# Kernel optimization log

Hardware: AMD Instinct MI355X
Metric: run time of the kernel (lower is better)

Reference implementation:

```python
"""One inference step of a 2-layer hybrid decoder trunk with Hymba-style parallel head groups.

Each layer: sandwich RMSNorm around (i) a token-mixing sub-layer whose single combined input
projection feeds four parallel mixers (multi-scale causal pooling | Conformer convolution module |
chunked causal spatial-gating MLP | short gated convolution), concatenated into one output
projection, and (ii) a dense squared-ReLU MLP. Prompt and sample requests share all weights.

Inputs:
  x_prompt    (BATCH, SEQ, D_MODEL)          positions 0..SEQ-1 (new sequences)
  x_sample    (DEC_BATCH, DEC_SEQ, D_MODEL)  positions PAST_LEN..PAST_LEN+DEC_SEQ-1
  state_pool  (DEPTH, DEC_BATCH, POOL_BUF, GROUP_WIDTH)       last 15 pooling-mixer input rows
  state_conv  (DEPTH, DEC_BATCH, CONV_WIDTH-1, GROUP_WIDTH)   last 30 GLU outputs (depthwise conv input)
  state_short (DEPTH, DEC_BATCH, SHORT_WIDTH-1, GROUP_WIDTH)  last 2 gated rows C*h (short conv input)
  weights with a leading DEPTH axis.
Returns the tuple
  (y_prompt (BATCH, SEQ, D_MODEL),
   y_sample (DEC_BATCH, DEC_SEQ, D_MODEL),
   new_pool_prompt  (DEPTH, BATCH, 15, 256),      new_pool_sample  (DEPTH, DEC_BATCH, 15, 256),
   new_conv_prompt  (DEPTH, BATCH, 30, 256),      new_conv_sample  (DEPTH, DEC_BATCH, 30, 256),
   new_short_prompt (DEPTH, BATCH, 2, 256),       new_short_sample (DEPTH, DEC_BATCH, 2, 256),
   chunk_v_sample   (DEPTH, DEC_BATCH, DEC_SEQ, 256))  normalised v rows opening the new 128-chunk
"""
import jax, jax.numpy as jnp
from jax import lax

D_MODEL = 1024
BATCH = 8
SEQ = 2048
DEPTH = 2
DEC_BATCH = 128
DEC_SEQ = 4
PAST_LEN = 16384

MIX_WIDTH = D_MODEL
N_MIXERS = 4
GROUP_WIDTH = MIX_WIDTH // N_MIXERS
N_SUB = 4
SUB_DIM = GROUP_WIDTH // N_SUB
POOL_WINDOWS = (2, 4, 8, 16)
POOL_BUF = max(POOL_WINDOWS) - 1
CONV_WIDTH = 31
SHORT_WIDTH = 3
CHUNK = 128
D_FF = 4 * D_MODEL
EPS = 1e-6
IN_WIDTH = GROUP_WIDTH * (1 + 2 + 2 + 3)


def rms_norm(x, g):
    xf = x.astype(jnp.float32)
    y = xf * lax.rsqrt(jnp.mean(xf * xf, axis=-1, keepdims=True) + EPS)
    return (y * g.astype(jnp.float32)).astype(x.dtype)


def layer_norm(x, g, b):
    xf = x.astype(jnp.float32)
    mu = jnp.mean(xf, axis=-1, keepdims=True)
    xc = xf - mu
    var = jnp.mean(xc * xc, axis=-1, keepdims=True)
    y = xc * lax.rsqrt(var + EPS) * g.astype(jnp.float32) + b.astype(jnp.float32)
    return y.astype(x.dtype)


def causal_depthwise_conv(x, buf, w):
    """x (B,T,C), buf (B,K-1,C) previous inputs, w (K,C); y[t] = sum_k w[k] * in[t-K+1+k]."""
    ext = jnp.concatenate([buf.astype(x.dtype), x], axis=1)
    k = w.shape[0]
    y = lax.conv_general_dilated(ext, w.astype(ext.dtype)[:, None, :], window_strides=(1,),
                                 padding="VALID", dimension_numbers=("NWC", "WIO", "NWC"),
                                 feature_group_count=x.shape[-1])
    return y, ext[:, ext.shape[1] - (k - 1):]


def pool_mixer(a, buf, pos0, w_pool, scale):
    """Multi-scale trailing mean pooling minus identity, per-group linear map, per-channel scale.
    a (B,T,256), buf (B,15,256), w_pool (4,64,64), scale (256,)."""
    bn, t, _ = a.shape
    p = POOL_BUF
    ext = jnp.concatenate([buf.astype(jnp.float32), a.astype(jnp.float32)], axis=1)
    cs = jnp.concatenate([jnp.zeros((bn, 1, GROUP_WIDTH), jnp.float32),
                          jnp.cumsum(ext, axis=1)], axis=1)
    pos = pos0 + jnp.arange(t)
    cur = ext[:, p:]
    outs = []
    for gi, w in enumerate(POOL_WINDOWS):
        sl = slice(gi * SUB_DIM, (gi + 1) * SUB_DIM)
        win_sum = cs[:, p + 1:p + 1 + t, sl] - cs[:, p + 1 - w:p + 1 - w + t, sl]
        cnt = jnp.minimum(w, pos + 1).astype(jnp.float32)[None, :, None]
        outs.append(win_sum / cnt - cur[..., sl])
    d = jnp.stack(outs, axis=2)
    y = jnp.einsum("btgc,gcd->btgd", d, w_pool.astype(jnp.float32)).reshape(bn, t, GROUP_WIDTH)
    y = y * scale.astype(jnp.float32)
    return y.astype(a.dtype), ext[:, ext.shape[1] - p:].astype(a.dtype)


def conformer_conv(z, buf, conv_w, conv_b, ln_g, ln_b):
    """GLU -> causal depthwise conv (31) -> per-head LayerNorm -> swish. z (B,T,512)."""
    p, gate = jnp.split(z, 2, axis=-1)
    g = p * jax.nn.sigmoid(gate)
    c, new_buf = causal_depthwise_conv(g, buf, conv_w)
    c = c + conv_b
    bn, t, _ = c.shape
    c = layer_norm(c.reshape(bn, t, N_SUB, SUB_DIM), ln_g.reshape(N_SUB, SUB_DIM),
                   ln_b.reshape(N_SUB, SUB_DIM))
    return jax.nn.silu(c).reshape(bn, t, GROUP_WIDTH), new_buf


def chunk_spatial_gating(z, ln_g, ln_b, w_s, b_s):
    """u * (W_s v + b) within 128-aligned chunks, W_s lower-triangular per head. z (B,T,512).
    The first local row is a chunk start (positions 0 and PAST_LEN are multiples of CHUNK)."""
    bn, t, _ = z.shape
    u, v = jnp.split(z, 2, axis=-1)
    v = layer_norm(v.reshape(bn, t, N_SUB, SUB_DIM), ln_g.reshape(N_SUB, SUB_DIM),
                   ln_b.reshape(N_SUB, SUB_DIM))
    n_chunks = -(-t // CHUNK)
    pad = n_chunks * CHUNK - t
    vp = jnp.pad(v, ((0, 0), (0, pad), (0, 0), (0, 0))).reshape(bn, n_chunks, CHUNK, N_SUB, SUB_DIM)
    mask = jnp.tril(jnp.ones((CHUNK, CHUNK), dtype=bool))
    w_causal = jnp.where(mask[None], w_s, jnp.zeros((), w_s.dtype))
    s = jnp.einsum("hts,bnshd->bnthd", w_causal, vp) + jnp.transpose(b_s)[None, None, :, :, None]
    s = s.reshape(bn, n_chunks * CHUNK, N_SUB, SUB_DIM)[:, :t].reshape(bn, t, GROUP_WIDTH)
    return u * s, v.reshape(bn, t, GROUP_WIDTH)


def short_gated_conv(z, buf, w):
    """B * conv3(C * h), z (B,T,768) = [B | C | h]."""
    bg, cg, h = jnp.split(z, 3, axis=-1)
    c, new_buf = causal_depthwise_conv(cg * h, buf, w)
    return bg * c, new_buf


def decoder_layer(x, pos0, pool_buf, conv_buf, short_buf, g_mix_pre, g_mix_post, g_ffn_pre,
                  g_ffn_post, w_in, w_out, w_pool, pool_scale, conv_w, conv_b, conv_ln_g,
                  conv_ln_b, sgu_ln_g, sgu_ln_b, sgu_w, sgu_b, short_w, w_up, w_down):
    gw = GROUP_WIDTH
    h = rms_norm(x, g_mix_pre)
    z = h @ w_in
    y_a, nb_pool = pool_mixer(z[..., :gw], pool_buf, pos0, w_pool, pool_scale)
    y_b, nb_conv = conformer_conv(z[..., gw:3 * gw], conv_buf, conv_w, conv_b, conv_ln_g, conv_ln_b)
    y_c, v_rows = chunk_spatial_gating(z[..., 3 * gw:5 * gw], sgu_ln_g, sgu_ln_b, sgu_w, sgu_b)
    y_d, nb_short = short_gated_conv(z[..., 5 * gw:], short_buf, short_w)
    o = jnp.concatenate([y_a, y_b, y_c, y_d], axis=-1) @ w_out
    x = x + rms_norm(o, g_mix_post)
    f = rms_norm(x, g_ffn_pre)
    f = jnp.square(jax.nn.relu(f @ w_up)) @ w_down
    x = x + rms_norm(f, g_ffn_post)
    return x, nb_pool, nb_conv, nb_short, v_rows


def setup_inputs(seed: int = 0) -> dict:
    key = jax.random.key(seed)
    ks = jax.random.split(key, 24)

    def nrm(k, shape, scale):
        return jax.random.normal(k, shape, jnp.float32) * scale

    return {
        "x_prompt": nrm(ks[0], (BATCH, SEQ, D_MODEL), 1.0),
        "x_sample": nrm(ks[1], (DEC_BATCH, DEC_SEQ, D_MODEL), 1.0),
        "state_pool": nrm(ks[2], (DEPTH, DEC_BATCH, POOL_BUF, GROUP_WIDTH), 1.0),
        "state_conv": nrm(ks[3], (DEPTH, DEC_BATCH, CONV_WIDTH - 1, GROUP_WIDTH), 0.5),
        "state_short": nrm(ks[4], (DEPTH, DEC_BATCH, SHORT_WIDTH - 1, GROUP_WIDTH), 1.0),
        "norm_mix_pre": 1.0 + nrm(ks[5], (DEPTH, D_MODEL), 0.1),
        "norm_mix_post": 1.0 + nrm(ks[6], (DEPTH, D_MODEL), 0.1),
        "norm_ffn_pre": 1.0 + nrm(ks[7], (DEPTH, D_MODEL), 0.1),
        "norm_ffn_post": 1.0 + nrm(ks[8], (DEPTH, D_MODEL), 0.1),
        "w_in": nrm(ks[9], (DEPTH, D_MODEL, IN_WIDTH), D_MODEL ** -0.5),
        "w_out": nrm(ks[10], (DEPTH, MIX_WIDTH, D_MODEL), MIX_WIDTH ** -0.5),
        "w_pool": nrm(ks[11], (DEPTH, N_SUB, SUB_DIM, SUB_DIM), SUB_DIM ** -0.5),
        "pool_scale": 1.0 + nrm(ks[12], (DEPTH, GROUP_WIDTH), 0.1),
        "conv_w": nrm(ks[13], (DEPTH, CONV_WIDTH, GROUP_WIDTH), CONV_WIDTH ** -0.5),
        "conv_b": nrm(ks[14], (DEPTH, GROUP_WIDTH), 0.01),
        "conv_ln_g": 1.0 + nrm(ks[15], (DEPTH, GROUP_WIDTH), 0.1),
        "conv_ln_b": nrm(ks[16], (DEPTH, GROUP_WIDTH), 0.01),
        "sgu_ln_g": 1.0 + nrm(ks[17], (DEPTH, GROUP_WIDTH), 0.1),
        "sgu_ln_b": nrm(ks[18], (DEPTH, GROUP_WIDTH), 0.01),
        "sgu_w": nrm(ks[19], (DEPTH, N_SUB, CHUNK, CHUNK), CHUNK ** -0.5),
        "sgu_b": 1.0 + nrm(ks[20], (DEPTH, N_SUB, CHUNK), 0.1),
        "short_w": nrm(ks[21], (DEPTH, SHORT_WIDTH, GROUP_WIDTH), SHORT_WIDTH ** -0.5),
        "w_ffn_up": nrm(ks[22], (DEPTH, D_MODEL, D_FF), D_MODEL ** -0.5),
        "w_ffn_down": nrm(ks[23], (DEPTH, D_FF, D_MODEL), D_FF ** -0.5),
    }


def reference(x_prompt, x_sample, state_pool, state_conv, state_short, norm_mix_pre,
              norm_mix_post, norm_ffn_pre, norm_ffn_post, w_in, w_out, w_pool, pool_scale,
              conv_w, conv_b, conv_ln_g, conv_ln_b, sgu_ln_g, sgu_ln_b, sgu_w, sgu_b, short_w,
              w_ffn_up, w_ffn_down):
    bp = x_prompt.shape[0]
    yp = x_prompt
    ys = x_sample
    pool_p, pool_s, conv_p, conv_s, short_p, short_s, v_s = [], [], [], [], [], [], []
    for l in range(DEPTH):
        params = (norm_mix_pre[l], norm_mix_post[l], norm_ffn_pre[l], norm_ffn_post[l], w_in[l],
                  w_out[l], w_pool[l], pool_scale[l], conv_w[l], conv_b[l], conv_ln_g[l],
                  conv_ln_b[l], sgu_ln_g[l], sgu_ln_b[l], sgu_w[l], sgu_b[l], short_w[l],
                  w_ffn_up[l], w_ffn_down[l])
        yp, pa, pb, pd, _ = decoder_layer(
            yp, 0,
            jnp.zeros((bp, POOL_BUF, GROUP_WIDTH), yp.dtype),
            jnp.zeros((bp, CONV_WIDTH - 1, GROUP_WIDTH), yp.dtype),
            jnp.zeros((bp, SHORT_WIDTH - 1, GROUP_WIDTH), yp.dtype),
            *params)
        ys, sa, sb, sd, sv = decoder_layer(ys, PAST_LEN, state_pool[l], state_conv[l],
                                           state_short[l], *params)
        pool_p.append(pa); pool_s.append(sa)
        conv_p.append(pb); conv_s.append(sb)
        short_p.append(pd); short_s.append(sd)
        v_s.append(sv)
    return (yp, ys, jnp.stack(pool_p), jnp.stack(pool_s), jnp.stack(conv_p), jnp.stack(conv_s),
            jnp.stack(short_p), jnp.stack(short_s), jnp.stack(v_s))
```

## Files before the change

kernel.hip:

```cpp
#include <hip/hip_runtime.h>
#include <hip/hip_cooperative_groups.h>
#include <cstdio>
#include <cstdint>
namespace pg8 {
#define PG8_LAS __attribute__((address_space(3)))
typedef unsigned short bf16_t;
typedef short bf16x8 __attribute__((ext_vector_type(8)));
typedef float f32x4 __attribute__((ext_vector_type(4)));
typedef unsigned u32x4 __attribute__((ext_vector_type(4)));
constexpr int KPAD = 64;
constexpr int BM = 256, BK = 64, HALF = 128, HTB = HALF * BK * 2  , STAGE_BYTES = 8 * HTB, NXCD = 8, WGM = 1;

__host__ __device__ __forceinline__ int lds_byte(int r, int c) { const int st = (r >> 4) * 2 + (c >> 5), rr = r & 15, cc = c & 31, ob = rr * 64 + cc * 2; return st * 1024 + (ob ^ (((ob >> 9) & 1) << 5)); }
__host__ __device__ __forceinline__ void stage_rc(int b, int& R, int& C) { const int st = b / 1024, sb = b % 1024, swz = sb ^ (((sb >> 9) & 1) << 5); R = (st >> 1) * 16 + swz / 64; C = (st & 1) * 32 + (swz % 64) / 2; }
__host__ __device__ __forceinline__ int perm32(int rho) { const int n = rho >> 4, i = rho & 15; return 8 * (i >> 2) + 4 * n + (i & 3); }

struct Unit { int pm, pn; };
struct Gemm { const bf16_t* A; const bf16_t* Bt; int M, N, K, lda, ldb; };

struct StaticOrder {
    int nM, nN, nwg, G, c;
    __host__ __device__ void init(int M, int N, int G_, int c_) { nM = M / BM; nN = N / BM; nwg = nM * nN; G = G_; c = c_; }
    __host__ __device__ bool next(int i, Unit& u) const {
        const long L = (long)i * G + c; if (L >= nwg) return false;
// ... 103 lines not shown
            PG8_LDB(B1, 0, 1); PG8_STAGE(PG8_SB(0, 0), b2, voffB);
            PG8_BAR; PG8_WAIT_L(0); PG8_MMA(0, 1, At, B1); PG8_BAR;
            PG8_LDA(At, 0, 1); PG8_STAGE(PG8_SA(0, 0), a2, voffA);
            PG8_BAR; PG8_WAIT_L(0); PG8_MMA(1, 0, At, B0); PG8_BAR; PG8_SCHED;
            PG8_STAGE(PG8_SB(0, 1), b2 + hstepB, voffB);
            PG8_WAIT_V(6); PG8_BAR; PG8_MMA(1, 1, At, B1); PG8_BAR;
            PG8_LDB(B0, 1, 0); PG8_SCHED; PG8_LDA(At, 1, 0); PG8_STAGE(PG8_SA(0, 1), a2 + hstepA, voffA);
            PG8_WAIT_L(8); PG8_BAR; PG8_WAIT_L(0); PG8_MMA(0, 0, At, B0); PG8_BAR; PG8_SCHED;
            PG8_LDB(B1, 1, 1); PG8_STAGE(PG8_SB(1, 0), b3, voffB);
            PG8_BAR; PG8_WAIT_L(0); PG8_MMA(0, 1, At, B1); PG8_BAR;
            PG8_LDA(At, 1, 1); PG8_STAGE(PG8_SA(1, 0), a3, voffA);
            PG8_BAR; PG8_WAIT_L(0); PG8_MMA(1, 0, At, B0); PG8_BAR; PG8_SCHED;
            PG8_STAGE(PG8_SB(1, 1), b3 + hstepB, voffB);
            PG8_WAIT_V(6); PG8_BAR; PG8_MMA(1, 1, At, B1); PG8_BAR;
            }
        }
        if constexpr (ALIGN_EPI) { if (wr == 0) PG8_BAR; }
        if constexpr (!Epi::AFTER_DRAIN) { E(acc, cur, wr, wc, fr, fq); S.done(cur); }
        if (!has_next) break;
#pragma unroll
        for (int a = 0; a < 2; ++a)
#pragma unroll
            for (int b = 0; b < 2; ++b)
#pragma unroll
                for (int m = 0; m < 4; ++m)
#pragma unroll
                    for (int n = 0; n < 2; ++n) acc[a][b][m][n] = (f32x4){0.f, 0.f, 0.f, 0.f};
        cur = nxt; cA = nA; cB = nB; ++ui;
        if constexpr (ALIGN_EPI) { if (wr == 1) PG8_BAR; }
    }
    PG8_WAIT_V(0);
    if constexpr (!ALIGN_EPI) { if (wr == 0) PG8_BAR; }
    PG8_BAR;
    if constexpr (Epi::AFTER_DRAIN) { E.fused(acc, cur, wr, wc, fr, fq, lds, wid, lane); S.done(cur); }
#undef PG8_SA
#undef PG8_SB
#undef PG8_STAGE
#undef PG8_LDA
#undef PG8_LDB
#undef PG8_MMA
#undef PG8_WAIT_V
#undef PG8_WAIT_L
#undef PG8_BAR
#undef PG8_SCHED
}
}

namespace cg = cooperative_groups;
#define LAS __attribute__((address_space(3)))
typedef unsigned short bf16;
typedef unsigned v4u __attribute__((ext_vector_type(4)));
typedef unsigned v2u __attribute__((ext_vector_type(2)));
typedef float f32x4 __attribute__((ext_vector_type(4)));
typedef short bf16x8 __attribute__((ext_vector_type(8)));

constexpr int NWAVES = 8;
constexpr int DM = 1024, FF = 4096, INW = 2048, GW = 256;
constexpr int ZP = INW + 64;
#ifndef HPAD
#define HPAD 0
#endif
#ifndef WPAD
#define WPAD 0
#endif
#ifndef APAD
#define APAD 0
#endif
constexpr int DP = DM + APAD;
#ifndef OPAD
#define OPAD 0
#endif
constexpr int OP = DM + OPAD;
constexpr int FP = FF + HPAD;
constexpr int MP = 16384, MS = 512, MT = MP + MS;
constexpr int SEQ = 2048, NBP = 8, NSB = 128, ST = 4, DEPTH = 2;
constexpr float EPS = 1e-6f;
constexpr size_t MiB = 1u << 20;
constexpr size_t WS_SGUW = 1 * MiB;
constexpr size_t WS_W = 2 * MiB, W_LAYER = 24 * MiB, W_IN = 0, W_OUT = 9 * MiB / 2, W_UP = 7 * MiB, W_DN = 31 * MiB / 2;
constexpr size_t WS_XN = 50 * MiB, WS_O = 84 * MiB, WS_H = 120 * MiB, WS_Z = 120 * MiB, WS_CAT = 189 * MiB, WS_RS = 254 * MiB  , WS_END = 255 * MiB;
static_assert(WS_Z + (size_t)16896 * ZP * 2 <= WS_CAT && WS_XN + (size_t)16896 * DP * 2 <= WS_O && WS_CAT + (size_t)16896 * DP * 2 <= WS_H + (size_t)16896 * FP * 2 && WS_H + (size_t)16896 * FP * 2 <= WS_END, "d_ws map");
constexpr int LDS_BYTES = 147456;
constexpr int MISC_OFF = LDS_BYTES - 256;
constexpr size_t WS_CTL = 0, CTL_ZERO_BYTES = 16 * 1024;
constexpr int WAVE_SCR = 17408;
constexpr size_t OUT_Y = 0;
constexpr size_t OUT_POOL_P = (size_t)MT * DM;
constexpr size_t OUT_POOL_S = OUT_POOL_P + (size_t)DEPTH * NBP * 15 * GW;
constexpr size_t OUT_CONV_P = OUT_POOL_S + (size_t)DEPTH * NSB * 15 * GW;
constexpr size_t OUT_CONV_S = OUT_CONV_P + (size_t)DEPTH * NBP * 30 * GW;
constexpr size_t OUT_SHORT_P = OUT_CONV_S + (size_t)DEPTH * NSB * 30 * GW;
constexpr size_t OUT_SHORT_S = OUT_SHORT_P + (size_t)DEPTH * NBP * 2 * GW;
constexpr size_t OUT_V_S = OUT_SHORT_S + (size_t)DEPTH * NSB * 2 * GW;
constexpr size_t OUT_END = OUT_V_S + (size_t)DEPTH * NSB * ST * GW;

__device__ __forceinline__ float bf2f(bf16 b) { return __uint_as_float(((unsigned)b) << 16); }
__device__ __forceinline__ unsigned f2bf(float f) { unsigned u = __float_as_uint(f); return (u + 0x7fffu + ((u >> 16) & 1u)) >> 16; }
__device__ __forceinline__ unsigned pk2(float lo, float hi) { return f2bf(lo) | (f2bf(hi) << 16); }
template <int CTRL, int ROWMASK> __device__ __forceinline__ float dpp_get(float v) { return __int_as_float(__builtin_amdgcn_update_dpp(0, __float_as_int(v), CTRL, ROWMASK, 0xF, false)); }
__device__ __forceinline__ float sum8(float v) { v += dpp_get<0xB1, 0xF>(v); v += dpp_get<0x4E, 0xF>(v); v += dpp_get<0x141, 0xF>(v); return v; }
__device__ __forceinline__ float wave_sum(float v) {
    v = sum8(v); v += dpp_get<0x140, 0xF>(v); v += dpp_get<0x142, 0xA>(v); v += dpp_get<0x143, 0xC>(v);
    return __int_as_float(__builtin_amdgcn_readlane(__float_as_int(v), 63));
}
__device__ __forceinline__ void unpack8(const v4u w, float (&f)[8]) {
    f[0] = __uint_as_float(w.x << 16); f[1] = __uint_as_float(w.x & 0xffff0000u); f[2] = __uint_as_float(w.y << 16); f[3] = __uint_as_float(w.y & 0xffff0000u);
    f[4] = __uint_as_float(w.z << 16); f[5] = __uint_as_float(w.z & 0xffff0000u); f[6] = __uint_as_float(w.w << 16); f[7] = __uint_as_float(w.w & 0xffff0000u); }
__device__ __forceinline__ v4u pack8(const float (&f)[8]) { v4u w; w.x = pg8::cvt_pk_bf16(f[0], f[1]); w.y = pg8::cvt_pk_bf16(f[2], f[3]); w.z = pg8::cvt_pk_bf16(f[4], f[5]); w.w = pg8::cvt_pk_bf16(f[6], f[7]); return w; }
__device__ __forceinline__ v4u ld16(const bf16* p) { return *(const v4u*)p; }
__device__ __forceinline__ float sigm(float x) { return __builtin_amdgcn_rcpf(1.f + __builtin_amdgcn_exp2f(-1.44269504f * x)); }
#define LDS_WAIT() asm volatile("s_waitcnt lgkmcnt(0)" ::: "memory")

__device__ __forceinline__ void transpose_item(const float* __restrict__ W, int K, int N, bf16* __restrict__ WT, const float* __restrict__ gk, LAS float* scr, int item, int lane) {
    const int nblk = N / 32, kb = item / nblk, nb = item % nblk, k0 = 64 * kb, n0 = 32 * nb;
#pragma unroll 8
    for (int i = 0; i < 32; ++i) { const int kk = 2 * i + (lane >> 5); float v = W[(size_t)(k0 + kk) * N + n0 + (lane & 31)]; if (gk) v *= gk[k0 + kk]; scr[kk * 33 + (lane & 31)] = v; }
    LDS_WAIT();
    const int c = lane & 7;
#pragma unroll
    for (int j = 0; j < 4; ++j) { const int n = (lane >> 3) + 8 * j; const LAS float* s = scr + (8 * c) * 33 + n;
        v4u o; o.x = pk2(s[0 * 33], s[1 * 33]); o.y = pk2(s[2 * 33], s[3 * 33]); o.z = pk2(s[4 * 33], s[5 * 33]); o.w = pk2(s[6 * 33], s[7 * 33]);
        *(v4u*)(WT + (size_t)(n0 + n) * K + k0 + 8 * c) = o; }
    LDS_WAIT();
}
struct TrDesc { const float* W; bf16* WT; const float* gk; int K, N, k0, n0; };
__device__ __forceinline__ void tr_load(float (&v)[32], const TrDesc& d, int lane) {
    const float* p = d.W + (size_t)(d.k0 + (lane >> 5)) * d.N + d.n0 + (lane & 31);
#pragma unroll
    for (int i = 0; i < 32; ++i) v[i] = __builtin_nontemporal_load(p + (size_t)(2 * i) * d.N);
}
__device__ __forceinline__ void tr_store(const float (&v)[32], const TrDesc& d, LAS float* scr, int lane) {
#pragma unroll
    for (int i = 0; i < 32; ++i) { const int kk = 2 * i + (lane >> 5); float x = v[i]; if (d.gk) x *= d.gk[d.k0 + kk]; scr[kk * 33 + (lane & 31)] = x; }
    LDS_WAIT();
    const int c = lane & 7;
#pragma unroll
    for (int j = 0; j < 4; ++j) { const int n = (lane >> 3) + 8 * j; const LAS float* s = scr + (8 * c) * 33 + n;
        v4u o; o.x = pg8::cvt_pk_bf16(s[0 * 33], s[1 * 33]); o.y = pg8::cvt_pk_bf16(s[2 * 33], s[3 * 33]); o.z = pg8::cvt_pk_bf16(s[4 * 33], s[5 * 33]); o.w = pg8::cvt_pk_bf16(s[6 * 33], s[7 * 33]);
        *(v4u*)(d.WT + (size_t)(d.n0 + n) * (d.K + WPAD) + d.k0 + 8 * c) = o; }
    LDS_WAIT();
}
__device__ __forceinline__ void fold_item(const float* __restrict__ W, bf16* __restrict__ WT, const float* __restrict__ wp, const float* __restrict__ ps, LAS float* scr, int item4, int lane) {
    const int K = DM, N = DM; const int item = item4 >> 2, q = item4 & 3; const int nblk = N / 32, g = item / nblk, nb = item % nblk, k0 = 64 * g, n0 = 32 * nb;
    LAS float* scr2 = scr + 64 * 33;
#pragma unroll 8
    for (int i = 0; i < 32; ++i) { const int kk = 2 * i + (lane >> 5); scr[kk * 33 + (lane & 31)] = W[(size_t)(k0 + kk) * N + n0 + (lane & 31)] * ps[k0 + kk]; }
    LDS_WAIT();
    const int n = lane & 31;
    LAS float* wpL = scr2 + 16 * 33;
    { const f32x4* src = (const f32x4*)(wp + (size_t)(g * 64 + 16 * q) * 64) + lane;
#pragma unroll
      for (int j = 0; j < 4; ++j) *(LAS f32x4*)(wpL + 4 * lane + 256 * j) = src[64 * j]; }
    LDS_WAIT();
#pragma unroll 2
    for (int i = 0; i < 8; ++i) { const int kl = 2 * i + (lane >> 5); const LAS float* wr = wpL + kl * 64; float a = 0.f;
#pragma unroll 16
        for (int d = 0; d < 64; ++d) a += wr[d] * scr[d * 33 + n];
        scr2[kl * 33 + n] = a; }
    LDS_WAIT();
    { const int ch = lane >> 5; const LAS float* s = scr2 + (8 * ch) * 33 + n;
        v4u o; o.x = pk2(s[0 * 33], s[1 * 33]); o.y = pk2(s[2 * 33], s[3 * 33]); o.z = pk2(s[4 * 33], s[5 * 33]); o.w = pk2(s[6 * 33], s[7 * 33]);
        *(v4u*)(WT + (size_t)(n0 + n) * (K + WPAD) + k0 + 16 * q + 8 * ch) = o; }
    LDS_WAIT();
}
struct XRow { f32x4 v[4]; };
__device__ __forceinline__ void xrow_load(XRow& r, const float* __restrict__ xrow, int lane) {
    const f32x4* xr = (const f32x4*)xrow + lane;
// ... 297 lines not shown
                                                const float* __restrict__ sb, float* __restrict__ vout, int seq, int h, int lane) {
    const int c = h * 64 + lane; const size_t rowbase = (size_t)MP + (size_t)seq * ST;
    const float gg = lg[c], bb = lb[c];
    float vn[ST];
#pragma unroll
    for (int t = 0; t < ST; ++t) { const float v = bf2f(Z[(rowbase + t) * ZP + 1024 + c]); const float mean = wave_sum(v) * (1.f / 64.f); const float d = v - mean; const float var = wave_sum(d * d) * (1.f / 64.f);
        vn[t] = d * rsqrtf(var + EPS) * gg + bb; vout[((size_t)seq * ST + t) * GW + c] = vn[t]; }
#pragma unroll
    for (int t = 0; t < ST; ++t) { float sv = sb[h * 128 + t];
#pragma unroll
        for (int s = 0; s <= t; ++s) sv += Wf[((size_t)h * 128 + t) * 128 + s] * vn[s];
        const float u = bf2f(Z[(rowbase + t) * ZP + 768 + c]);
        CAT[(rowbase + t) * DP + 512 + c] = (bf16)f2bf(u * sv); }
}

#define XB_TMO      128
#define XB_XCNT(j)  (256  + 64 * (j))
#define XB_XSUB(j)  (1280 + 64 * (j))
#define XB_XGEN(j)  (2304 + 64 * (j))
#define XB_TOP      3328
#define XB_TOPGEN   3392
#define XCD_BAR_WORDS 3456
#define XB_SPIN_CAP (1u << 18)

__device__ __forceinline__ unsigned xb_ld(unsigned* p)              { return __hip_atomic_load(p, __ATOMIC_RELAXED, __HIP_MEMORY_SCOPE_AGENT); }
__device__ __forceinline__ unsigned xb_add(unsigned* p, unsigned v) { return __hip_atomic_fetch_add(p, v, __ATOMIC_RELAXED, __HIP_MEMORY_SCOPE_AGENT); }
__device__ __forceinline__ unsigned xb_xcc_id() { return (unsigned)__builtin_amdgcn_s_getreg((3 << 11) | 20) & 0xFu; }
#define XB_SPIN(cond, bar) do { unsigned _sp = 0; while (cond) { __builtin_amdgcn_s_sleep(1); \
    if ((++_sp & 255u) == 0u) { if (xb_ld(&(bar)[XB_TMO])) break; if (_sp > XB_SPIN_CAP) { atomicAdd(&(bar)[XB_TMO], 1u); break; } } } } while (0)

struct XcdBarrier {
    unsigned* bar; unsigned x;
    volatile LAS unsigned* st;
};

__device__ __forceinline__ XcdBarrier xcd_barrier_post(unsigned* bar, volatile LAS unsigned* st) {
    XcdBarrier b; b.bar = bar; b.x = xb_xcc_id(); b.st = st;
    if (threadIdx.x == 0) (void)xb_add(&bar[XB_XCNT(b.x)], 1u);
    return b;
}
__device__ __forceinline__ void xcd_barrier_complete(unsigned* bar, unsigned x, unsigned& nloc, unsigned& nx) {
    const unsigned G = gridDim.x * gridDim.y * gridDim.z;
    unsigned sum, cnt, mine, sp = 0u;
    for (;;) {
        sum = 0u; cnt = 0u; mine = 0u;
#pragma unroll
        for (unsigned j = 0; j < 16; ++j) { const unsigned c = xb_ld(&bar[XB_XCNT(j)]); sum += c; cnt += (c > 0u) ? 1u : 0u; mine = (j == x) ? c : mine; }
        if (sum == G) break;
        __builtin_amdgcn_s_sleep(1);
        if ((++sp & 255u) == 0u) { if (xb_ld(&bar[XB_TMO])) break; if (sp > XB_SPIN_CAP) { atomicAdd(&bar[XB_TMO], 1u); break; } }
    }
    nloc = mine > 0u ? mine : 1u; nx = cnt > 0u ? cnt : 1u;
}

__device__ __forceinline__ void xcd_barrier(const XcdBarrier& b) {
    asm volatile("s_waitcnt vmcnt(0)" ::: "memory");
    __syncthreads();
    if (threadIdx.x == 0) {
        unsigned* bar = b.bar;
        __builtin_amdgcn_s_waitcnt(0);
        unsigned nloc = b.st[0], nx = b.st[1];
        if (nloc == 0u) { xcd_barrier_complete(bar, b.x, nloc, nx); b.st[0] = nloc; b.st[1] = nx; }
        const unsigned old = xb_add(&bar[XB_XSUB(b.x)], 1u);
        const unsigned gen = old / nloc;
        if (old + 1u == (gen + 1u) * nloc) {
            __builtin_amdgcn_fence(__ATOMIC_RELEASE, "agent");
            asm volatile("s_waitcnt vmcnt(0)" ::: "memory");
            const unsigned og = xb_add(&bar[XB_TOP], 1u);
            const unsigned tg = og / nx;
            if (og + 1u == (tg + 1u) * nx) xb_add(&bar[XB_TOPGEN], 1u);
            else XB_SPIN(xb_ld(&bar[XB_TOPGEN]) == tg, bar);
            __builtin_amdgcn_fence(__ATOMIC_ACQUIRE, "agent");
            xb_add(&bar[XB_XGEN(b.x)], 1u);
            asm volatile("s_waitcnt vmcnt(0)" ::: "memory");
        } else {
            XB_SPIN(xb_ld(&bar[XB_XGEN(b.x)]) == gen, bar);
            __builtin_amdgcn_fence(__ATOMIC_ACQUIRE, "agent");
            asm volatile("s_waitcnt vmcnt(0)" ::: "memory");
        }
    }
    __syncthreads();
}

template <int NT, int ACT, int K>
__device__ __forceinline__ void small_gemm_tile(LAS unsigned char* lds, const bf16* __restrict__ A, const bf16* __restrict__ Bt, bf16* __restrict__ O, int ldc, int lda, int ldb, const float* __restrict__ rs, int m0, int n0, int tid) {
    constexpr int NC = 16 * NT, KW = K / 8, NCH = KW / 128;
    const int wave = __builtin_amdgcn_readfirstlane(tid >> 6), lane = tid & 63, fr = lane & 15, fq = lane >> 4;
    const bf16* ap = A + (size_t)(m0 + fr) * lda + wave * KW + fq * 8;
    const bf16* bp = Bt + (size_t)(n0 + fr) * ldb + wave * KW + fq * 8;
    f32x4 acc[4][NT];
#pragma unroll
    for (int m = 0; m < 4; ++m)
#pragma unroll
        for (int n = 0; n < NT; ++n) acc[m][n] = (f32x4){0.f, 0.f, 0.f, 0.f};
    if constexpr (NCH == 1) {
        bf16x8 fa[4][4], fb[4][NT];
#pragma unroll
        for (int s_ = 0; s_ < 4; ++s_) {
#pragma unroll
            for (int m = 0; m < 4; ++m) fa[s_][m] = *(const bf16x8*)(ap + (size_t)m * 16 * lda + s_ * 32);
#pragma unroll
            for (int n = 0; n < NT; ++n) fb[s_][n] = *(const bf16x8*)(bp + (size_t)n * 16 * ldb + s_ * 32); }
        __builtin_amdgcn_sched_barrier(0);
#pragma unroll
        for (int s_ = 0; s_ < 4; ++s_)
#pragma unroll
            for (int m = 0; m < 4; ++m)
#pragma unroll
                for (int n = 0; n < NT; ++n) acc[m][n] = __builtin_amdgcn_mfma_f32_16x16x32_bf16(fa[s_][m], fb[s_][n], acc[m][n], 0, 0, 0);
        __builtin_amdgcn_sched_barrier(0);
    } else {
        constexpr int NC2 = KW / 64;
        bf16x8 fa[3][2][4], fb[3][2][NT];
#define SG_LD(buf, c) do { _Pragma("unroll") for (int s_ = 0; s_ < 2; ++s_) { \
            _Pragma("unroll") for (int m = 0; m < 4; ++m) fa[buf][s_][m] = *(const bf16x8*)(ap + (size_t)m * 16 * lda + (c) * 64 + s_ * 32); \
            _Pragma("unroll") for (int n = 0; n < NT; ++n) fb[buf][s_][n] = *(const bf16x8*)(bp + (size_t)n * 16 * ldb + (c) * 64 + s_ * 32); } } while (0)
        SG_LD(0, 0); SG_LD(1, 1);
        __builtin_amdgcn_sched_barrier(0);
#pragma unroll
        for (int c = 0; c < NC2; ++c) {
            if (c + 2 < NC2) SG_LD((c + 2) % 3, c + 2);
            __builtin_amdgcn_sched_barrier(0);
#pragma unroll
            for (int s_ = 0; s_ < 2; ++s_)
#pragma unroll
                for (int m = 0; m < 4; ++m)
#pragma unroll
                    for (int n = 0; n < NT; ++n) acc[m][n] = __builtin_amdgcn_mfma_f32_16x16x32_bf16(fa[c % 3][s_][m], fb[c % 3][s_][n], acc[m][n], 0, 0, 0);
            __builtin_amdgcn_sched_barrier(0);
        }
#undef SG_LD
    }
    LAS float* P = (LAS float*)lds + wave * (64 * NC);
#pragma unroll
    for (int m = 0; m < 4; ++m)
#pragma unroll
        for (int n = 0; n < NT; ++n)
#pragma unroll
            for (int i = 0; i < 4; ++i) P[(m * 16 + fq * 4 + i) * NC + n * 16 + fr] = acc[m][n][i];
    __syncthreads();
    constexpr int EPT = 64 * NC / 512;
    const int e0 = tid * EPT, row = e0 / NC, col = e0 % NC;
    float r[EPT];
#pragma unroll
    for (int j = 0; j < EPT; ++j) r[j] = 0.f;
#pragma unroll
    for (int w = 0; w < 8; ++w) { const LAS f32x4* q = (const LAS f32x4*)((LAS float*)lds + w * (64 * NC) + e0);
#pragma unroll
        for (int j = 0; j < EPT / 4; ++j) { const f32x4 v = q[j]; r[4 * j] += v[0]; r[4 * j + 1] += v[1]; r[4 * j + 2] += v[2]; r[4 * j + 3] += v[3]; } }
    if (rs) { const float sc = rs[m0 + row];
#pragma unroll
        for (int j = 0; j < EPT; ++j) r[j] *= sc; }
    if (ACT == 1) {
#pragma unroll
        for (int j = 0; j < EPT; ++j) { const float t = fmaxf(r[j], 0.f); r[j] = t * t; } }
    bf16* op = O + (size_t)(m0 + row) * ldc + n0 + col;
    if (EPT == 8) { v4u w; w.x = pk2(r[0], r[1]); w.y = pk2(r[2], r[3]); w.z = pk2(r[4 % EPT], r[5 % EPT]); w.w = pk2(r[6 % EPT], r[7 % EPT]); *(v4u*)op = w; }
    else { v2u w; w.x = pk2(r[0], r[1]); w.y = pk2(r[2], r[3]); *(v2u*)op = w; }
    __syncthreads();
}

#define SMALL_TN(j, ntn) ((((j) >> 8) * 32 + ((j) & 7) * 4 + (((j) >> 3) & 3)))
constexpr int NPH = 15;
#ifndef REP_PRO
#define REP_PRO 1
#endif
#ifndef REP_GEMM
#define REP_GEMM 1
#endif
#ifndef REP_MIX
#define REP_MIX 1
#endif
#ifndef REP_SYNC
#define REP_SYNC 1
#endif
struct Args { const float* in[24]; float* out; unsigned char* ws; int ph_lo, ph_hi; };
__global__ void __launch_bounds__(NWAVES * 64, 2) hybrid_fwd(Args args) {
    extern __shared__ __attribute__((aligned(16))) unsigned char lds_raw[];
    LAS unsigned char* lds = (LAS unsigned char*)lds_raw;
    volatile LAS unsigned* MISC = (volatile LAS unsigned*)(lds + MISC_OFF);
    if (threadIdx.x < 64) MISC[threadIdx.x] = 0u;
    __syncthreads();
    (void)xcd_barrier_post((unsigned*)(args.ws + WS_CTL), MISC + 8);
    for (int ph = args.ph_lo; ph < args.ph_hi;) {
        int tid = threadIdx.x; asm volatile("" : "+v"(tid));
        const int lane = tid & 63, wave = __builtin_amdgcn_readfirstlane(tid >> 6);
        const int G = gridDim.x; const int bx = blockIdx.x;
        unsigned char* ws = args.ws;
        if (ph == 0) {
            const int vcu = (G % 8 == 0) ? (bx % 8) * (G / 8) + bx / 8 : bx; const int gw = vcu * NWAVES + wave, NGW = G * NWAVES;
            LAS float* scr = (LAS float*)(lds + wave * WAVE_SCR);
            bf16* XN = (bf16*)(ws + WS_XN); bf16* SGW = (bf16*)(ws + WS_SGUW);
            constexpr int I_FOLD = 4 * (DM / 32), I_OUT = (DM / 64) * (DM / 32) - I_FOLD, I_IN = (DM / 64) * (INW / 32), I_UP = (DM / 64) * (FF / 32), I_DN = (FF / 64) * (DM / 32);
            constexpr int I_LAYER = I_OUT + I_IN + I_UP + I_DN, I_ALL = DEPTH * I_LAYER;
            const int gwf = (NGW == 2048) ? (wave < 4 ? vcu * 4 + wave : 1024 + vcu * 4 + (wave - 4)) : gw;
            for (int it = gwf; it < DEPTH * I_FOLD * 4; it += NGW) { const int l = it / (I_FOLD * 4), r = it % (I_FOLD * 4);
                fold_item(args.in[10] + (size_t)l * DM * DM, (bf16*)(ws + WS_W + (size_t)l * W_LAYER + W_OUT), args.in[11] + (size_t)l * 4 * 64 * 64, args.in[12] + (size_t)l * GW, scr, r, lane); }
#define TR_DECODE(it_, d_) do { const int l_ = (it_) / I_LAYER; int r_ = (it_) % I_LAYER; unsigned char* wl_ = ws + WS_W + (size_t)l_ * W_LAYER; int nblk_; \
                if (r_ < I_OUT) { r_ += I_FOLD; d_.W = args.in[10] + (size_t)l_ * DM * DM; d_.WT = (bf16*)(wl_ + W_OUT); d_.gk = nullptr; d_.K = DM; d_.N = DM; } \
                else if ((r_ -= I_OUT) < I_IN) { d_.W = args.in[9] + (size_t)l_ * DM * INW; d_.WT = (bf16*)(wl_ + W_IN); d_.gk = args.in[5] + (size_t)l_ * DM; d_.K = DM; d_.N = INW; } \
                else if ((r_ -= I_IN) < I_UP) { d_.W = args.in[22] + (size_t)l_ * DM * FF; d_.WT = (bf16*)(wl_ + W_UP); d_.gk = args.in[7] + (size_t)l_ * DM; d_.K = DM; d_.N = FF; } \
                else { r_ -= I_UP; d_.W = args.in[23] + (size_t)l_ * FF * DM; d_.WT = (bf16*)(wl_ + W_DN); d_.gk = nullptr; d_.K = FF; d_.N = DM; } \
                nblk_ = d_.N / 32; d_.k0 = 64 * (r_ / nblk_); d_.n0 = 32 * (r_ % nblk_); } while (0)
            { const int TSTEP = NGW; int it = NGW - 1 - gwf;
              if (it >= 0 && it < I_ALL) {
                TrDesc d0, d1, d2; TR_DECODE(it, d0);
                float va[32], vb[32], vc[32];
                tr_load(va, d0, lane);
                { const int q = it + TSTEP < I_ALL ? it + TSTEP : it; TR_DECODE(q, d1); }
                tr_load(vb, d1, lane);
#pragma unroll 1
                for (; it < I_ALL; it += TSTEP) {
                    { const int q = it + 2 * TSTEP < I_ALL ? it + 2 * TSTEP : it; TR_DECODE(q, d2); }
                    tr_load(vc, d2, lane);
                    tr_store(va, d0, scr, lane);
#pragma unroll
                    for (int i = 0; i < 32; ++i) { va[i] = vb[i]; vb[i] = vc[i]; }
                    d0 = d1; d1 = d2;
                }
              }
            }
#undef TR_DECODE
#define X_SRC(m) ((m) < MP ? args.in[0] + (size_t)(m) * DM : args.in[1] + (size_t)((m) - MP) * DM)
            if (gw < MT) { XRow x0, x1, x2;
                xrow_load(x0, X_SRC(gw), lane);
                { const int mb = gw + NGW < MT ? gw + NGW : gw; xrow_load(x1, X_SRC(mb), lane); }
#pragma unroll 1
                for (int m = gw; m < MT; m += NGW) {
                    { const int mc = m + 2 * NGW < MT ? m + 2 * NGW : m; xrow_load(x2, X_SRC(mc), lane); }
                    xrow_finish(x0, (bf16*)args.out + (size_t)m * 2 * DM, (float*)(ws + WS_RS) + m, lane);
                    x0 = x1; x1 = x2;
                } }
#undef X_SRC

            for (int e = bx * (NWAVES * 64) + tid; e < DEPTH * 4 * 128 * 128; e += G * NWAVES * 64) { const int t = (e >> 7) & 127, s = e & 127; SGW[e] = (bf16)(s <= t ? f2bf(args.in[19][e]) : 0u); }
        } else {
            const int l = (ph - 1) / 7, k = (ph - 1) - 7 * l;
            unsigned char* wl = ws + WS_W + (size_t)l * W_LAYER;
            if (k == 0 || k == 2 || k == 5) {
                const bf16* A = k == 0 ? (const bf16*)args.out : (const bf16*)(ws + (k == 2 ? WS_CAT : WS_H));
                const bf16* Bt = (const bf16*)(wl + (k == 0 ? W_IN : k == 2 ? W_OUT : W_DN));
                bf16* O = (bf16*)(ws + (k == 0 ? WS_Z : WS_O));
                const int N = k == 0 ? INW : DM, K = k == 5 ? FF : DM;
                pg8::Gemm g{A, Bt, MP, N, K, k == 5 ? FP : k == 0 ? 2 * DM : DP, K + WPAD}; pg8::StaticOrder S; S.init(MP, N, G, bx);
                pg8::EpiBf16<0> E{O, k == 0 ? ZP : OP, k == 0 ? (const float*)(ws + WS_RS) : nullptr};
                pg8::gemm_phase<pg8::EpiBf16<0>, pg8::StaticOrder, true, true>(lds, g, S, E, tid);
                if (k == 0) { for (int j = bx; j < (MS / 64) * (INW / 64); j += G) small_gemm_tile<4, 0, DM>(lds, A, Bt, O, ZP, 2 * DM, DM + WPAD, (const float*)(ws + WS_RS), MP + ((j >> 5) & 7) * 64, SMALL_TN(j, INW / 64) * 64, tid); }
                else { for (int j = bx; j < (MS / 64) * (DM / 32); j += G) { if (k == 2) small_gemm_tile<2, 0, DM>(lds, A, Bt, O, OP, DP, DM + WPAD, nullptr, MP + ((j >> 5) & 7) * 64, SMALL_TN(j, DM / 32) * 32, tid); else small_gemm_tile<2, 0, FF>(lds, A, Bt, O, OP, FP, FF + WPAD, nullptr, MP + ((j >> 5) & 7) * 64, SMALL_TN(j, DM / 32) * 32, tid); } }
            } else if (k == 4) {
                pg8::Gemm g{(const bf16*)args.out, (const bf16*)(wl + W_UP), MP, FF, DM, 2 * DM, DM + WPAD}; pg8::StaticOrder S; S.init(MP, FF, G, bx);
                pg8::EpiBf16<1> E{(bf16*)(ws + WS_H), FP, (const float*)(ws + WS_RS)};
                pg8::gemm_phase<pg8::EpiBf16<1>, pg8::StaticOrder, true, true>(lds, g, S, E, tid);
                for (int j = bx; j < (MS / 64) * (FF / 64); j += G) small_gemm_tile<4, 1, DM>(lds, (const bf16*)args.out, (const bf16*)(wl + W_UP), (bf16*)(ws + WS_H), FP, 2 * DM, DM + WPAD, (const float*)(ws + WS_RS), MP + ((j >> 5) & 7) * 64, SMALL_TN(j, FF / 64) * 64, tid);
            } else if (k == 1) {
                const int vcu = (G % 8 == 0) ? (bx % 8) * (G / 8) + bx / 8 : bx; const int NGW = G * NWAVES;
                const int gw = (NGW == 2048) ? (wave < 2 ? vcu * 2 + wave : 512 + vcu * 6 + (wave - 2)) : vcu * NWAVES + wave;
                LAS float* scr = (LAS float*)(lds + wave * WAVE_SCR);
                const bf16* ZB = (const bf16*)(ws + WS_Z); bf16* CAT = (bf16*)(ws + WS_CAT); const bf16* SGW = (const bf16*)(ws + WS_SGUW) + (size_t)l * 4 * 128 * 128;
                float* out = args.out;
                constexpr int NU_SGU = 512, NU_CONV = 2048, NU_SEG = 1024, NU_SMP = 2048, NU = NU_SGU + NU_CONV + 2 * NU_SEG + NU_SMP;
#pragma unroll 1
                for (int ui = 0; ; ++ui) {
                    int u;
                    if (NGW != 2048) { u = ui * NGW + gw; if (u >= NU) break; }
                    else { if (ui >= 4) break;
                        if (gw < 512) { if (ui == 0) u = gw; else if (ui == 1) u = NU_SGU + 1536 + gw; else break; }
                        else { const int g5 = gw - 512; if (ui == 0) u = NU_SGU + g5; else { const int sidx = (ui - 1) * 1536 + g5; if (sidx >= 2 * NU_SEG + NU_SMP) break; u = NU_SGU + NU_CONV + sidx; } } }
                    int lane = tid & 63; asm volatile("" : "+v"(lane));
                    if (u < NU_SGU) { sgu_unit(ZB, CAT, SGW, args.in[17] + (size_t)l * GW, args.in[18] + (size_t)l * GW, args.in[20] + (size_t)l * 4 * 128, u >> 2, u & 3, (LAS bf16*)scr, lane); continue; }
                    int r = u - NU_SGU;
                    if (r < NU_CONV) { const int seg = r >> 2, h = r & 3, seq = seg >> 6, t0 = (seg & 63) * 32;
                        conv_unit_p(ZB, CAT, out + OUT_CONV_P + (size_t)l * NBP * 30 * GW, args.in[13] + (size_t)l * 31 * GW, args.in[14] + (size_t)l * GW, args.in[15] + (size_t)l * GW, args.in[16] + (size_t)l * GW, seq, t0, h, scr, lane);
                        continue; }
                    r -= NU_CONV;
                    if (r < 2 * NU_SEG) { const int ty = r / NU_SEG, q = r % NU_SEG, seg = q >> 2, h = q & 3, seq = seg >> 5, t0 = (seg & 31) * 64;
                        if (ty == 0) { float* np = out + OUT_POOL_P + (size_t)l * NBP * 15 * GW;
                            if (h == 0) pool_unit_p<2>(ZB, CAT, np, seq, t0, h, lane); else if (h == 1) pool_unit_p<4>(ZB, CAT, np, seq, t0, h, lane);
                            else if (h == 2) pool_unit_p<8>(ZB, CAT, np, seq, t0, h, lane); else pool_unit_p<16>(ZB, CAT, np, seq, t0, h, lane); }
                        else short_unit_p(ZB, CAT, out + OUT_SHORT_P + (size_t)l * NBP * 2 * GW, args.in[21] + (size_t)l * 3 * GW, seq, t0, h, lane);
                        continue; }
                    r -= 2 * NU_SEG;
                    { const int ty = r >> 9, q = r & 511, seq = q >> 2, h = q & 3;
                        if (ty == 0) conv_unit<true>(ZB, CAT, args.in[3] + (size_t)l * NSB * 30 * GW, out + OUT_CONV_S + (size_t)l * NSB * 30 * GW, args.in[13] + (size_t)l * 31 * GW, args.in[14] + (size_t)l * GW, args.in[15] + (size_t)l * GW, args.in[16] + (size_t)l * GW, seq, 0, ST, h, scr, lane);
                        else if (ty == 1) { const float* sp = args.in[2] + (size_t)l * NSB * 15 * GW; float* np = out + OUT_POOL_S + (size_t)l * NSB * 15 * GW;
                            if (h == 0) pool_sample_unit<2>(ZB, CAT, sp, np, seq, h, lane); else if (h == 1) pool_sample_unit<4>(ZB, CAT, sp, np, seq, h, lane); else if (h == 2) pool_sample_unit<8>(ZB, CAT, sp, np, seq, h, lane); else pool_sample_unit<16>(ZB, CAT, sp, np, seq, h, lane); }
                        else if (ty == 2) short_unit<true>(ZB, CAT, args.in[4] + (size_t)l * NSB * 2 * GW, out + OUT_SHORT_S + (size_t)l * NSB * 2 * GW, args.in[21] + (size_t)l * 3 * GW, seq, 0, ST, h, lane);
                        else sgu_sample_unit(ZB, CAT, args.in[19] + (size_t)l * 4 * 128 * 128, args.in[17] + (size_t)l * GW, args.in[18] + (size_t)l * GW, args.in[20] + (size_t)l * 4 * 128, out + OUT_V_S + (size_t)l * NSB * ST * GW, seq, h, lane); }
                }
            } else {
                const int vcu = (G % 8 == 0) ? (bx % 8) * (G / 8) + bx / 8 : bx; const int gw = vcu * NWAVES + wave, NGW = G * NWAVES;
                const float* g = args.in[k == 3 ? 6 : 8] + (size_t)l * DM;
                float* X = args.out; const bf16* OB = (const bf16*)(ws + WS_O); float* RS = (float*)(ws + WS_RS);
                const bool from_input = (l == 0 && k == 3), write_xn = !(l == DEPTH - 1 && k == 6);
                f32x4 gg[4];
#pragma unroll
                for (int j = 0; j < 4; ++j) gg[j] = ((const f32x4*)g + lane)[64 * j];
                const int m_lo = 0;
#define EW_X32(m) ((m) < MP ? args.in[0] + (size_t)(m) * DM : args.in[1] + (size_t)((m) - MP) * DM)
                bf16* X16 = (bf16*)args.out;
                const bool dst16 = write_xn;
                { EwRow r0, r1, r2;
                  const int ma = m_lo + gw;
                  if (ma < MT) {
                    ew_load(r0, X16 + (size_t)ma * 2 * DM, OB + (size_t)ma * OP, lane);
                    { const int mb = ma + NGW < MT ? ma + NGW : ma; ew_load(r1, X16 + (size_t)mb * 2 * DM, OB + (size_t)mb * OP, lane); }
#pragma unroll 1
                    for (int m = ma; m < MT; m += NGW) {
                        { const int mc = m + 2 * NGW < MT ? m + 2 * NGW : m; ew_load(r2, X16 + (size_t)mc * 2 * DM, OB + (size_t)mc * OP, lane); }
                        ew_finish(r0, gg, X + (size_t)m * DM, X16 + (size_t)m * 2 * DM, dst16, RS + m, write_xn, lane);
                        r0 = r1; r1 = r2;
                    }
                  }
                }
#undef EW_X32
            }
        }
        ++ph;
        if (ph < args.ph_hi) {
            if (args.ph_lo < 0) cg::this_grid().sync();
            else { XcdBarrier b; b.bar = (unsigned*)(args.ws + WS_CTL); b.x = xb_xcc_id(); b.st = (volatile LAS unsigned*)(lds + MISC_OFF) + 8; xcd_barrier(b); }
        }
    }
}

#ifndef MK_N_LAUNCHES
#define MK_N_LAUNCHES 1
#endif
extern "C" void kernel_launch(void* const* d_in, const int* in_sizes, int n_in, void* d_out, int out_size, void* d_ws, size_t ws_size, hipStream_t stream) {
    static int grid = 0;
    if (grid == 0) {
        if (n_in != 24 || (size_t)out_size != OUT_END || ws_size < WS_END) { fprintf(stderr, "kernel_launch: unexpected shapes (n_in %d out %d ws %zu)\n", n_in, out_size, ws_size); grid = -1; return; }
        int dev = 0, cus = 0, per_cu = 0;
        if (hipGetDevice(&dev) != hipSuccess || hipDeviceGetAttribute(&cus, hipDeviceAttributeMultiprocessorCount, dev) != hipSuccess) { grid = -1; return; }
        if (hipFuncSetAttribute((const void*)hybrid_fwd, hipFuncAttributeMaxDynamicSharedMemorySize, LDS_BYTES) != hipSuccess) { fprintf(stderr, "kernel_launch: hipFuncSetAttribute failed\n"); grid = -1; return; }
        if (hipOccupancyMaxActiveBlocksPerMultiprocessor(&per_cu, (const void*)hybrid_fwd, NWAVES * 64, LDS_BYTES) != hipSuccess || per_cu < 1) per_cu = 1;
        (void)hipGetLastError();
        grid = cus * per_cu;
    }
    if (grid < 0) return;
    if (hipMemsetAsync((char*)d_ws + WS_CTL, 0, CTL_ZERO_BYTES, stream) != hipSuccess) { fprintf(stderr, "kernel_launch: hipMemsetAsync failed\n"); return; }
    Args a{};
    for (int i = 0; i < 24; ++i) a.in[i] = (const float*)d_in[i];
    a.out = (float*)d_out; a.ws = (unsigned char*)d_ws;
#if MK_N_LAUNCHES == 1
    a.ph_lo = 0; a.ph_hi = NPH;
    void* kargs[] = {&a};
    hipError_t e = hipLaunchCooperativeKernel((const void*)hybrid_fwd, dim3(grid), dim3(NWAVES * 64), kargs, LDS_BYTES, stream);
    if (e != hipSuccess) fprintf(stderr, "cooperative launch failed: %s (grid %d)\n", hipGetErrorString(e), grid);
#else
    for (int p = 0; p < NPH; ++p) { a.ph_lo = p; a.ph_hi = p + 1; hipLaunchKernelGGL(hybrid_fwd, dim3(grid), dim3(NWAVES * 64), LDS_BYTES, stream, a); }
#endif
}
```

Measured before the change: 962.8 us.

## Replace grid barriers with per-group local barriers via row-affinity partitioning

Rows are remapped so that each group of 32 blocks (blockIdx&7) owns a contiguous slice of prompt and sample rows across the elementwise, mixer and small-GEMM phases. Most phase boundaries can then use a counter barrier local to that group instead of a device-wide XCD barrier. When the group is confirmed to sit on a single XCD, the release fence is skipped. The small-GEMM tile order is also changed. The risk is correctness if any phase still reads rows written by another group, and it relies on grid==256 and NGW==2048.

```diff
diff --git a/kernel.hip b/kernel.hip
--- a/kernel.hip
+++ b/kernel.hip
@@ -209,7 +209,7 @@
 static_assert(WS_Z + (size_t)16896 * ZP * 2 <= WS_CAT && WS_XN + (size_t)16896 * DP * 2 <= WS_O && WS_CAT + (size_t)16896 * DP * 2 <= WS_H + (size_t)16896 * FP * 2 && WS_H + (size_t)16896 * FP * 2 <= WS_END, "d_ws map");
 constexpr int LDS_BYTES = 147456;
 constexpr int MISC_OFF = LDS_BYTES - 256;
-constexpr size_t WS_CTL = 0, CTL_ZERO_BYTES = 16 * 1024;
+constexpr size_t WS_CTL = 0, CTL_ZERO_BYTES = 64 * 1024;
 constexpr int WAVE_SCR = 17408;
 constexpr size_t OUT_Y = 0;
 constexpr size_t OUT_POOL_P = (size_t)MT * DM;
@@ -673,6 +673,21 @@
     __syncthreads();
 }
 
+#define GB_CNT(x)  (8192 + 64 * (x))
+#define GB_MASK(x) (9216 + 64 * (x))
+__device__ __forceinline__ void group_barrier(unsigned* ctl, int x, unsigned target, bool coloc) {
+    asm volatile("s_waitcnt vmcnt(0)" ::: "memory");
+    __syncthreads();
+    if (threadIdx.x == 0) {
+        if (!coloc) { __builtin_amdgcn_fence(__ATOMIC_RELEASE, "agent"); asm volatile("s_waitcnt vmcnt(0)" ::: "memory"); }
+        (void)xb_add(&ctl[GB_CNT(x)], 1u);
+        XB_SPIN(xb_ld(&ctl[GB_CNT(x)]) < target, ctl);
+        __builtin_amdgcn_fence(__ATOMIC_ACQUIRE, "agent");
+        asm volatile("s_waitcnt vmcnt(0)" ::: "memory");
+    }
+    __syncthreads();
+}
+
 template <int NT, int ACT, int K>
 __device__ __forceinline__ void small_gemm_tile(LAS unsigned char* lds, const bf16* __restrict__ A, const bf16* __restrict__ Bt, bf16* __restrict__ O, int ldc, int lda, int ldb, const float* __restrict__ rs, int m0, int n0, int tid) {
     constexpr int NC = 16 * NT, KW = K / 8, NCH = KW / 128;
@@ -751,7 +766,7 @@
     __syncthreads();
 }
 
-#define SMALL_TN(j, ntn) ((((j) >> 8) * 32 + ((j) & 7) * 4 + (((j) >> 3) & 3)))
+#define SMALL_TN(j, ntn) (((j) >> 8) * 32 + (((j) >> 3) & 31))
 constexpr int NPH = 15;
 #ifndef REP_PRO
 #define REP_PRO 1
@@ -773,6 +788,8 @@
     if (threadIdx.x < 64) MISC[threadIdx.x] = 0u;
     __syncthreads();
     (void)xcd_barrier_post((unsigned*)(args.ws + WS_CTL), MISC + 8);
+    if (threadIdx.x == 0) atomicOr((unsigned*)(args.ws + WS_CTL) + GB_MASK(blockIdx.x & 7), 1u << xb_xcc_id());
+    unsigned gbn = 0;
     for (int ph = args.ph_lo; ph < args.ph_hi;) {
         int tid = threadIdx.x; asm volatile("" : "+v"(tid));
         const int lane = tid & 63, wave = __builtin_amdgcn_readfirstlane(tid >> 6);
@@ -813,15 +830,21 @@
             }
 #undef TR_DECODE
 #define X_SRC(m) ((m) < MP ? args.in[0] + (size_t)(m) * DM : args.in[1] + (size_t)((m) - MP) * DM)
-            if (gw < MT) { XRow x0, x1, x2;
-                xrow_load(x0, X_SRC(gw), lane);
-                { const int mb = gw + NGW < MT ? gw + NGW : gw; xrow_load(x1, X_SRC(mb), lane); }
+            { const bool aff = false; const int x = vcu >> 5, wl = (vcu & 31) * NWAVES + wave;
+              const int nk = aff ? 8 + (wl < 64 ? 1 : 0) : (gw < MT ? (MT - gw + NGW - 1) / NGW : 0);
+#define PR_ROW(k) (aff ? ((k) < 8 ? 2048 * x + 256 * (k) + wl : MP + 64 * x + wl) : gw + (k) * NGW)
+              if (nk > 0) { XRow x0, x1, x2;
+                { const int ma = PR_ROW(0); xrow_load(x0, X_SRC(ma), lane); }
+                { const int kb = 1 < nk ? 1 : 0; const int mb = PR_ROW(kb); xrow_load(x1, X_SRC(mb), lane); }
 #pragma unroll 1
-                for (int m = gw; m < MT; m += NGW) {
-                    { const int mc = m + 2 * NGW < MT ? m + 2 * NGW : m; xrow_load(x2, X_SRC(mc), lane); }
+                for (int k = 0; k < nk; ++k) {
+                    { const int kc = k + 2 < nk ? k + 2 : k; const int mc = PR_ROW(kc); xrow_load(x2, X_SRC(mc), lane); }
+                    const int m = PR_ROW(k);
                     xrow_finish(x0, (bf16*)args.out + (size_t)m * 2 * DM, (float*)(ws + WS_RS) + m, lane);
                     x0 = x1; x1 = x2;
                 } }
+#undef PR_ROW
+            }
 #undef X_SRC
 
             for (int e = bx * (NWAVES * 64) + tid; e < DEPTH * 4 * 128 * 128; e += G * NWAVES * 64) { const int t = (e >> 7) & 127, s = e & 127; SGW[e] = (bf16)(s <= t ? f2bf(args.in[19][e]) : 0u); }
@@ -836,13 +859,13 @@
                 pg8::Gemm g{A, Bt, MP, N, K, k == 5 ? FP : k == 0 ? 2 * DM : DP, K + WPAD}; pg8::StaticOrder S; S.init(MP, N, G, bx);
                 pg8::EpiBf16<0> E{O, k == 0 ? ZP : OP, k == 0 ? (const float*)(ws + WS_RS) : nullptr};
                 pg8::gemm_phase<pg8::EpiBf16<0>, pg8::StaticOrder, true, true>(lds, g, S, E, tid);
-                if (k == 0) { for (int j = bx; j < (MS / 64) * (INW / 64); j += G) small_gemm_tile<4, 0, DM>(lds, A, Bt, O, ZP, 2 * DM, DM + WPAD, (const float*)(ws + WS_RS), MP + ((j >> 5) & 7) * 64, SMALL_TN(j, INW / 64) * 64, tid); }
-                else { for (int j = bx; j < (MS / 64) * (DM / 32); j += G) { if (k == 2) small_gemm_tile<2, 0, DM>(lds, A, Bt, O, OP, DP, DM + WPAD, nullptr, MP + ((j >> 5) & 7) * 64, SMALL_TN(j, DM / 32) * 32, tid); else small_gemm_tile<2, 0, FF>(lds, A, Bt, O, OP, FP, FF + WPAD, nullptr, MP + ((j >> 5) & 7) * 64, SMALL_TN(j, DM / 32) * 32, tid); } }
+                if (k == 0) { for (int j = bx; j < (MS / 64) * (INW / 64); j += G) small_gemm_tile<4, 0, DM>(lds, A, Bt, O, ZP, 2 * DM, DM + WPAD, (const float*)(ws + WS_RS), MP + (j & 7) * 64, SMALL_TN(j, INW / 64) * 64, tid); }
+                else { for (int j = bx; j < (MS / 64) * (DM / 32); j += G) { if (k == 2) small_gemm_tile<2, 0, DM>(lds, A, Bt, O, OP, DP, DM + WPAD, nullptr, MP + (j & 7) * 64, SMALL_TN(j, DM / 32) * 32, tid); else small_gemm_tile<2, 0, FF>(lds, A, Bt, O, OP, FP, FF + WPAD, nullptr, MP + (j & 7) * 64, SMALL_TN(j, DM / 32) * 32, tid); } }
             } else if (k == 4) {
                 pg8::Gemm g{(const bf16*)args.out, (const bf16*)(wl + W_UP), MP, FF, DM, 2 * DM, DM + WPAD}; pg8::StaticOrder S; S.init(MP, FF, G, bx);
                 pg8::EpiBf16<1> E{(bf16*)(ws + WS_H), FP, (const float*)(ws + WS_RS)};
                 pg8::gemm_phase<pg8::EpiBf16<1>, pg8::StaticOrder, true, true>(lds, g, S, E, tid);
-                for (int j = bx; j < (MS / 64) * (FF / 64); j += G) small_gemm_tile<4, 1, DM>(lds, (const bf16*)args.out, (const bf16*)(wl + W_UP), (bf16*)(ws + WS_H), FP, 2 * DM, DM + WPAD, (const float*)(ws + WS_RS), MP + ((j >> 5) & 7) * 64, SMALL_TN(j, FF / 64) * 64, tid);
+                for (int j = bx; j < (MS / 64) * (FF / 64); j += G) small_gemm_tile<4, 1, DM>(lds, (const bf16*)args.out, (const bf16*)(wl + W_UP), (bf16*)(ws + WS_H), FP, 2 * DM, DM + WPAD, (const float*)(ws + WS_RS), MP + (j & 7) * 64, SMALL_TN(j, FF / 64) * 64, tid);
             } else if (k == 1) {
                 const int vcu = (G % 8 == 0) ? (bx % 8) * (G / 8) + bx / 8 : bx; const int NGW = G * NWAVES;
                 const int gw = (NGW == 2048) ? (wave < 2 ? vcu * 2 + wave : 512 + vcu * 6 + (wave - 2)) : vcu * NWAVES + wave;
@@ -855,8 +878,12 @@
                     int u;
                     if (NGW != 2048) { u = ui * NGW + gw; if (u >= NU) break; }
                     else { if (ui >= 4) break;
-                        if (gw < 512) { if (ui == 0) u = gw; else if (ui == 1) u = NU_SGU + 1536 + gw; else break; }
-                        else { const int g5 = gw - 512; if (ui == 0) u = NU_SGU + g5; else { const int sidx = (ui - 1) * 1536 + g5; if (sidx >= 2 * NU_SEG + NU_SMP) break; u = NU_SGU + NU_CONV + sidx; } } }
+                        const int x = vcu >> 5, cl_ = vcu & 31;
+                        if (wave < 2) { const int a_l = cl_ * 2 + wave; if (ui == 0) u = 64 * x + a_l; else if (ui == 1) u = NU_SGU + 256 * x + 192 + a_l; else break; }
+                        else { const int b_l = cl_ * 6 + (wave - 2);
+                            if (ui == 0) u = NU_SGU + 256 * x + b_l;
+                            else { const int ll = (ui - 1) * 192 + b_l; if (ll >= 512) break;
+                                if (ll < 128) u = NU_SGU + NU_CONV + 128 * x + ll; else if (ll < 256) u = NU_SGU + NU_CONV + NU_SEG + 128 * x + (ll - 128); else { const int ls = ll - 256; u = NU_SGU + NU_CONV + 2 * NU_SEG + (ls >> 6) * 512 + (16 * x + ((ls >> 2) & 15)) * 4 + (ls & 3); } } } }
                     int lane = tid & 63; asm volatile("" : "+v"(lane));
                     if (u < NU_SGU) { sgu_unit(ZB, CAT, SGW, args.in[17] + (size_t)l * GW, args.in[18] + (size_t)l * GW, args.in[20] + (size_t)l * 4 * 128, u >> 2, u & 3, (LAS bf16*)scr, lane); continue; }
                     int r = u - NU_SGU;
@@ -890,25 +917,32 @@
 #define EW_X32(m) ((m) < MP ? args.in[0] + (size_t)(m) * DM : args.in[1] + (size_t)((m) - MP) * DM)
                 bf16* X16 = (bf16*)args.out;
                 const bool dst16 = write_xn;
-                { EwRow r0, r1, r2;
-                  const int ma = m_lo + gw;
-                  if (ma < MT) {
-                    ew_load(r0, X16 + (size_t)ma * 2 * DM, OB + (size_t)ma * OP, lane);
-                    { const int mb = ma + NGW < MT ? ma + NGW : ma; ew_load(r1, X16 + (size_t)mb * 2 * DM, OB + (size_t)mb * OP, lane); }
+                { const bool aff = (NGW == 2048); const int x = vcu >> 5, wl = (vcu & 31) * NWAVES + wave;
+                  const int nk = aff ? 8 + (wl < 64 ? 1 : 0) : (gw < MT ? (MT - gw + NGW - 1) / NGW : 0);
+#define EW_ROW(k) (aff ? ((k) < 8 ? 2048 * x + 256 * (k) + wl : MP + 64 * x + wl) : gw + (k) * NGW)
+                  if (nk > 0) { EwRow r0, r1, r2;
+                    { const int ma = EW_ROW(0); ew_load(r0, X16 + (size_t)ma * 2 * DM, OB + (size_t)ma * OP, lane); }
+                    { const int kb = 1 < nk ? 1 : 0; const int mb = EW_ROW(kb); ew_load(r1, X16 + (size_t)mb * 2 * DM, OB + (size_t)mb * OP, lane); }
 #pragma unroll 1
-                    for (int m = ma; m < MT; m += NGW) {
-                        { const int mc = m + 2 * NGW < MT ? m + 2 * NGW : m; ew_load(r2, X16 + (size_t)mc * 2 * DM, OB + (size_t)mc * OP, lane); }
+                    for (int k = 0; k < nk; ++k) {
+                        { const int kc = k + 2 < nk ? k + 2 : k; const int mc = EW_ROW(kc); ew_load(r2, X16 + (size_t)mc * 2 * DM, OB + (size_t)mc * OP, lane); }
+                        const int m = EW_ROW(k);
                         ew_finish(r0, gg, X + (size_t)m * DM, X16 + (size_t)m * 2 * DM, dst16, RS + m, write_xn, lane);
                         r0 = r1; r1 = r2;
                     }
                   }
+#undef EW_ROW
                 }
 #undef EW_X32
             }
         }
         ++ph;
         if (ph < args.ph_hi) {
+            const int kd = (ph - 2) % 7;
+            const bool local = (gridDim.x == 256) && ph >= 2 && kd != 3 && kd != 6;
             if (args.ph_lo < 0) cg::this_grid().sync();
+            else if (local) { unsigned* ctl = (unsigned*)(args.ws + WS_CTL); const int x = blockIdx.x & 7; ++gbn;
+                const unsigned mk = xb_ld(&ctl[GB_MASK(x)]); group_barrier(ctl, x, 32u * gbn, (mk & (mk - 1u)) == 0u && mk != 0u); }
             else { XcdBarrier b; b.bar = (unsigned*)(args.ws + WS_CTL); b.x = xb_xcc_id(); b.st = (volatile LAS unsigned*)(lds + MISC_OFF) + 8; xcd_barrier(b); }
         }
     }
```

New measurement: 930.9 us. 3.3% less time.
